# Optimization experiments

Measured on AMD Instinct MI355X. Metric: run time of the kernel, lower is better.

The kernel has to match this reference:

```python
import math
import jax, jax.numpy as jnp
from jax import lax

D_MODEL = 2048
BATCH = 1
SEQ = 16384
DEPTH = 2

ATT_HEADS = 8
ATT_QK_DIM = 64
ATT_V_DIM = 2 * ATT_QK_DIM
ATT_WIDTH = ATT_HEADS * ATT_V_DIM
Q_BLOCK = 128
ROPE_THETA = 500000.0
ROT_DIM = ATT_QK_DIM // 4
POOL_WINDOWS = (2, 4, 8, 16)
N_POOL = len(POOL_WINDOWS)
POOL_CH = 128
POOL_WIDTH = N_POOL * POOL_CH
SSM_GROUP_CH = 16
SSM_WIDTH = 512
SSM_GROUPS = SSM_WIDTH // SSM_GROUP_CH
SSM_STATE = 64
D_FF = 4 * D_MODEL
N_BRANCH = 3
DEEPNORM_ALPHA = (2.0 * DEPTH) ** 0.25
DEEPNORM_BETA = (8.0 * DEPTH) ** -0.25
LN_EPS = 1e-5

Q_COLS = ATT_HEADS * 2 * ATT_QK_DIM
K_COLS = ATT_HEADS * 2 * ATT_QK_DIM
V_COLS = ATT_HEADS * ATT_V_DIM
GATE_COLS = N_BRANCH * D_MODEL
IN_COLS = Q_COLS + K_COLS + V_COLS + POOL_WIDTH + SSM_WIDTH + GATE_COLS
SPLITS = [Q_COLS, Q_COLS + K_COLS, Q_COLS + K_COLS + V_COLS,
          Q_COLS + K_COLS + V_COLS + POOL_WIDTH,
          Q_COLS + K_COLS + V_COLS + POOL_WIDTH + SSM_WIDTH]


def layer_norm(x, g, b):
    xf = x.astype(jnp.float32)
    mu = jnp.mean(xf, axis=-1, keepdims=True)
    var = jnp.mean(jnp.square(xf - mu), axis=-1, keepdims=True)
    return ((xf - mu) * lax.rsqrt(var + LN_EPS)).astype(x.dtype) * g + b


def rotary_tables(positions):
    inv_freq = ROPE_THETA ** (-jnp.arange(0, ROT_DIM, 2, dtype=jnp.float32) / ROT_DIM)
    ang = positions.astype(jnp.float32)[..., None] * inv_freq
    return jnp.cos(ang)[:, :, None, None, :], jnp.sin(ang)[:, :, None, None, :]


def apply_partial_rotary(t, cos, sin):
    half = ROT_DIM // 2
    tr = t[..., :ROT_DIM].astype(jnp.float32)
    t1, t2 = tr[..., :half], tr[..., half:]
    rot = jnp.concatenate([t1 * cos - t2 * sin, t2 * cos + t1 * sin], axis=-1).astype(t.dtype)
    return jnp.concatenate([rot, t[..., ROT_DIM:]], axis=-1)


def diff_attention(q, k, v, lam):
    bsz, s = q.shape[0], q.shape[1]
    nb = s // Q_BLOCK
    scale = 1.0 / math.sqrt(ATT_QK_DIM)
    k1, k2 = k[..., 0, :], k[..., 1, :]
    qb1 = jnp.moveaxis(q[..., 0, :].reshape(bsz, nb, Q_BLOCK, ATT_HEADS, ATT_QK_DIM), 1, 0)
    qb2 = jnp.moveaxis(q[..., 1, :].reshape(bsz, nb, Q_BLOCK, ATT_HEADS, ATT_QK_DIM), 1, 0)
    kpos = jnp.arange(s)
    neg = jnp.finfo(jnp.float32).min

    def block(args):
        i, a1, a2 = args
        qpos = i * Q_BLOCK + jnp.arange(Q_BLOCK)
        mask = (kpos[None, :] <= qpos[:, None])[None, None]
        s1 = jnp.einsum('bqhd,bkhd->bhqk', a1, k1).astype(jnp.float32) * scale
        s2 = jnp.einsum('bqhd,bkhd->bhqk', a2, k2).astype(jnp.float32) * scale
        p1 = jax.nn.softmax(jnp.where(mask, s1, neg), axis=-1)
        p2 = jax.nn.softmax(jnp.where(mask, s2, neg), axis=-1)
        attn = (p1 - lam * p2).astype(v.dtype)
        return jnp.einsum('bhqk,bkhd->bqhd', attn, v)

    out = lax.map(block, (jnp.arange(nb), qb1, qb2))
    return jnp.moveaxis(out, 0, 1).reshape(bsz, s, ATT_HEADS, ATT_V_DIM)


def multiscale_pool(u, w_pool, pool_scale):
    bsz, s, _ = u.shape
    uf = u.astype(jnp.float32).reshape(bsz, s, N_POOL, POOL_CH)
    cs0 = jnp.concatenate([jnp.zeros((bsz, 1, N_POOL, POOL_CH), jnp.float32),
                           jnp.cumsum(uf, axis=1)], axis=1)
    t = jnp.arange(s)
    outs = []
    for g, w in enumerate(POOL_WINDOWS):
        lo = jnp.pad(cs0[:, :, g], ((0, 0), (w - 1, 0), (0, 0)))[:, :s]
        cnt = jnp.minimum(t + 1, w).astype(jnp.float32)[None, :, None]
        outs.append((cs0[:, 1:, g] - lo) / cnt - uf[:, :, g])
    pooled = jnp.stack(outs, axis=2).astype(u.dtype)
    mixed = jnp.einsum('bsgc,gcd->bsgd', pooled, w_pool)
    return mixed.reshape(bsz, s, POOL_WIDTH) * pool_scale


def s5_ssm(u, a_re, a_im, log_dt, b_re, b_im, c_re, c_im, d_skip):
    f32 = jnp.float32
    bsz, s, _ = u.shape
    uf = u.astype(f32).reshape(bsz, s, SSM_GROUPS, SSM_GROUP_CH)
    ar, ai = a_re.astype(f32), a_im.astype(f32)
    dt = jnp.exp(log_dt.astype(f32))[:, None]
    mag = jnp.exp(ar * dt)
    ab_re, ab_im = mag * jnp.cos(ai * dt), mag * jnp.sin(ai * dt)
    den = ar * ar + ai * ai
    nr, ni = ab_re - 1.0, ab_im
    f_re = (nr * ar + ni * ai) / den
    f_im = (ni * ar - nr * ai) / den
    br, bi = b_re.astype(f32), b_im.astype(f32)
    bb_re = f_re[..., None] * br - f_im[..., None] * bi
    bb_im = f_re[..., None] * bi + f_im[..., None] * br
    bu_re = jnp.einsum('bsgh,gph->bsgp', uf, bb_re)
    bu_im = jnp.einsum('bsgh,gph->bsgp', uf, bb_im)
    a_re_t = jnp.broadcast_to(ab_re, bu_re.shape)
    a_im_t = jnp.broadcast_to(ab_im, bu_im.shape)

    def combine(e1, e2):
        a1r, a1i, b1r, b1i = e1
        a2r, a2i, b2r, b2i = e2
        return (a2r * a1r - a2i * a1i, a2r * a1i + a2i * a1r,
                a2r * b1r - a2i * b1i + b2r, a2r * b1i + a2i * b1r + b2i)

    _, _, xr, xi = lax.associative_scan(combine, (a_re_t, a_im_t, bu_re, bu_im), axis=1)
    y = (jnp.einsum('bsgp,ghp->bsgh', xr, c_re.astype(f32))
         - jnp.einsum('bsgp,ghp->bsgh', xi, c_im.astype(f32))
         + d_skip.astype(f32).reshape(SSM_GROUPS, SSM_GROUP_CH) * uf)
    return y.reshape(bsz, s, SSM_WIDTH).astype(u.dtype)


def setup_inputs(seed: int = 0) -> dict:
    key = jax.random.key(seed)
    ks = jax.random.split(key, 32)
    L = DEPTH

    def nrm(k, shape, scale):
        return jax.random.normal(k, shape, jnp.float32) * scale

    n_idx = jnp.arange(SSM_STATE, dtype=jnp.float32)
    return {
        "x": nrm(ks[0], (BATCH, SEQ, D_MODEL), 1.0),
        "positions": jnp.broadcast_to(jnp.arange(SEQ, dtype=jnp.int32)[None, :], (BATCH, SEQ)),
        "ln_in_g": 1.0 + nrm(ks[1], (D_MODEL,), 0.02),
        "ln_in_b": nrm(ks[2], (D_MODEL,), 0.02),
        "w_in": nrm(ks[3], (L, D_MODEL, IN_COLS), D_MODEL ** -0.5),
        "b_gate": nrm(ks[4], (L, GATE_COLS), 0.02),
        "lam_q1": nrm(ks[5], (L, ATT_QK_DIM), 0.1),
        "lam_k1": nrm(ks[6], (L, ATT_QK_DIM), 0.1),
        "lam_q2": nrm(ks[7], (L, ATT_QK_DIM), 0.1),
        "lam_k2": nrm(ks[8], (L, ATT_QK_DIM), 0.1),
        "subln_g": 1.0 + nrm(ks[9], (L, ATT_V_DIM), 0.02),
        "pool_w": nrm(ks[10], (L, N_POOL, POOL_CH, POOL_CH), POOL_CH ** -0.5),
        "pool_scale": 1.0 + nrm(ks[11], (L, POOL_WIDTH), 0.02),
        "ssm_a_re": -0.5 * jnp.exp(nrm(ks[12], (L, SSM_GROUPS, SSM_STATE), 0.01)),
        "ssm_a_im": math.pi * n_idx + nrm(ks[13], (L, SSM_GROUPS, SSM_STATE), 0.01),
        "ssm_log_dt": jax.random.uniform(ks[14], (L, SSM_GROUPS), jnp.float32,
                                         math.log(1e-3), math.log(1e-1)),
        "ssm_b_re": nrm(ks[15], (L, SSM_GROUPS, SSM_STATE, SSM_GROUP_CH), (2.0 * SSM_GROUP_CH) ** -0.5),
        "ssm_b_im": nrm(ks[16], (L, SSM_GROUPS, SSM_STATE, SSM_GROUP_CH), (2.0 * SSM_GROUP_CH) ** -0.5),
        "ssm_c_re": nrm(ks[17], (L, SSM_GROUPS, SSM_GROUP_CH, SSM_STATE), 0.5),
        "ssm_c_im": nrm(ks[18], (L, SSM_GROUPS, SSM_GROUP_CH, SSM_STATE), 0.5),
        "ssm_d": nrm(ks[19], (L, SSM_WIDTH), 1.0),
        "glu_w": nrm(ks[20], (L, SSM_WIDTH, SSM_WIDTH), SSM_WIDTH ** -0.5),
        "glu_b": nrm(ks[21], (L, SSM_WIDTH), 0.02),
        "proj_attn": nrm(ks[22], (L, ATT_WIDTH, D_MODEL), ATT_WIDTH ** -0.5),
        "proj_pool": nrm(ks[23], (L, POOL_WIDTH, D_MODEL), POOL_WIDTH ** -0.5),
        "proj_ssm": nrm(ks[24], (L, SSM_WIDTH, D_MODEL), SSM_WIDTH ** -0.5),
        "w_out": nrm(ks[25], (L, D_MODEL, D_MODEL), DEEPNORM_BETA * D_MODEL ** -0.5),
        "ln1_g": 1.0 + nrm(ks[26], (L, D_MODEL), 0.02),
        "ln1_b": nrm(ks[27], (L, D_MODEL), 0.02),
        "w_up": nrm(ks[28], (L, D_MODEL, D_FF), D_MODEL ** -0.5),
        "w_down": nrm(ks[29], (L, D_FF, D_MODEL), DEEPNORM_BETA * D_FF ** -0.5),
        "ln2_g": 1.0 + nrm(ks[30], (L, D_MODEL), 0.02),
        "ln2_b": nrm(ks[31], (L, D_MODEL), 0.02),
    }


def reference(x, positions, ln_in_g, ln_in_b, w_in, b_gate, lam_q1, lam_k1, lam_q2, lam_k2,
              subln_g, pool_w, pool_scale, ssm_a_re, ssm_a_im, ssm_log_dt, ssm_b_re, ssm_b_im,
              ssm_c_re, ssm_c_im, ssm_d, glu_w, glu_b, proj_attn, proj_pool, proj_ssm, w_out,
              ln1_g, ln1_b, w_up, w_down, ln2_g, ln2_b):
    bsz, s, _ = x.shape
    h = layer_norm(x, ln_in_g, ln_in_b)
    cos, sin = rotary_tables(positions)
    for l in range(DEPTH):
        lam_init = 0.8 - 0.6 * math.exp(-0.3 * l)
        proj = h @ w_in[l]
        q, k, v, u_pool, u_ssm, g = jnp.split(proj, SPLITS, axis=-1)
        gates = jax.nn.sigmoid(g + b_gate[l]).reshape(bsz, s, N_BRANCH, D_MODEL)

        q = apply_partial_rotary(q.reshape(bsz, s, ATT_HEADS, 2, ATT_QK_DIM), cos, sin)
        k = apply_partial_rotary(k.reshape(bsz, s, ATT_HEADS, 2, ATT_QK_DIM), cos, sin)
        v = v.reshape(bsz, s, ATT_HEADS, ATT_V_DIM)
        f32 = jnp.float32
        lam = (jnp.exp(jnp.sum(lam_q1[l].astype(f32) * lam_k1[l].astype(f32)))
               - jnp.exp(jnp.sum(lam_q2[l].astype(f32) * lam_k2[l].astype(f32))) + lam_init)
        o = diff_attention(q, k, v, lam)
        of = o.astype(f32)
        o = (of * lax.rsqrt(jnp.mean(of * of, axis=-1, keepdims=True) + LN_EPS)).astype(x.dtype)
        y_attn = (o * subln_g[l] * (1.0 - lam_init)).reshape(bsz, s, ATT_WIDTH)

        y_pool = multiscale_pool(u_pool, pool_w[l], pool_scale[l])

        y_s = jax.nn.gelu(s5_ssm(u_ssm, ssm_a_re[l], ssm_a_im[l], ssm_log_dt[l], ssm_b_re[l],
                                 ssm_b_im[l], ssm_c_re[l], ssm_c_im[l], ssm_d[l]))
        y_ssm = y_s * jax.nn.sigmoid(y_s @ glu_w[l] + glu_b[l])

        merged = (gates[:, :, 0] * (y_attn @ proj_attn[l])
                  + gates[:, :, 1] * (y_pool @ proj_pool[l])
                  + gates[:, :, 2] * (y_ssm @ proj_ssm[l]))
        h = layer_norm(DEEPNORM_ALPHA * h + merged @ w_out[l], ln1_g[l], ln1_b[l])

        ff = jnp.square(jax.nn.relu(h @ w_up[l])) @ w_down[l]
        h = layer_norm(DEEPNORM_ALPHA * h + ff, ln2_g[l], ln2_b[l])
    return h
```

## Files before the change

kernel.hip:

```cpp
#include <hip/hip_runtime.h>
#include <hip/hip_cooperative_groups.h>
#include <hip/hip_bf16.h>
#include <cstdio>
#include <cstdint>
#include <cmath>
namespace cg = cooperative_groups;
namespace pg8 {
#define PG8_LAS __attribute__((address_space(3)))
typedef unsigned short bf16_t;
typedef short bf16x8 __attribute__((ext_vector_type(8)));
typedef float f32x4 __attribute__((ext_vector_type(4)));
typedef unsigned u32x4 __attribute__((ext_vector_type(4)));
constexpr int BM = 256, BK = 64, HALF = 128, HTB = HALF * BK * 2  , STAGE_BYTES = 8 * HTB, NXCD = 8, WGM = 8;

__host__ __device__ __forceinline__ int lds_byte(int r, int c) { const int st = (r >> 4) * 2 + (c >> 5), rr = r & 15, cc = c & 31, ob = rr * 64 + cc * 2; return st * 1024 + (ob ^ (((ob >> 9) & 1) << 5)); }
__host__ __device__ __forceinline__ void stage_rc(int b, int& R, int& C) { const int st = b / 1024, sb = b % 1024, swz = sb ^ (((sb >> 9) & 1) << 5); R = (st >> 1) * 16 + swz / 64; C = (st & 1) * 32 + (swz % 64) / 2; }
__host__ __device__ __forceinline__ int perm32(int rho) { const int n = rho >> 4, i = rho & 15; return 8 * (i >> 2) + 4 * n + (i & 3); }

struct Unit { int pm, pn; };
struct Gemm { const bf16_t* A; const bf16_t* Bt; int M, N, K; };

struct StaticOrder {
    int nM, nN, nwg, G, c;
    __host__ __device__ void init(int M, int N, int G_, int c_) { nM = M / BM; nN = N / BM; nwg = nM * nN; G = G_; c = c_; }
// ... 443 lines not shown
  DMA_K(0,0);DMA_V(0,0);DMA_K(1,SLOTB);
  bf16x8 qr[4];
  #pragma unroll
  for(int d0=0;d0<4;++d0)qr[d0]=*reinterpret_cast<const bf16x8*>(&Qw[(long)r32*DM+d0*16+hi*8]);
  float mhat=0.f,l_reg=0.f;f32x16 o[4];o[0]=f32x16{};o[1]=f32x16{};o[2]=f32x16{};o[3]=f32x16{};const f32x16 negm=f32x16{};
  const int qrel=wid*QBLK+r32;
  #define CMASK(P0,P1,t) do{int jb_=(t)-(NT-4); if(jb_>=0)cmask(P0,P1,jb_,qrel,hi);}while(0)
  bool resc=false;
  #define START(P0,P1) do{ const float rm=rowmax(P0,P1); resc=false; \
    { const float dl=rm; mhat=fadd_s(mhat,dl); \
      _Pragma("unroll") for(int r=0;r<16;++r){P0[r]=fsub_s(P0[r],dl);P1[r]=fsub_s(P1[r],dl);} \
      } \
    _Pragma("unroll") for(int r=0;r<16;++r)P0[r]=__builtin_amdgcn_exp2f(P0[r]); }while(0)
  #define RESC() do{ if(resc){ asm volatile("s_waitcnt lgkmcnt(0)":::"memory"); \
      _Pragma("unroll") for(int d_=0;d_<4;++d_) _Pragma("unroll") for(int r=0;r<16;++r)o[d_][r]*=wsf[crow(r,hi)]; } }while(0)
  f32x16 pA0,pA1,pB0,pB1;
  int sl_prev=0,sl_cur=0,sl_next=SLOTB;
  #define ROT() do{sl_prev=sl_cur;sl_cur=sl_next;sl_next=(sl_next==(NSLOT-1)*SLOTB)?0:sl_next+SLOTB;}while(0)
  DMA_K(2,2*SLOTB);
  WAIT_BAR(4);
  qkt(pA0,pA1,Kbase,qr,negm,r32,hi);asm volatile("s_nop 15\n\ts_nop 7":"+v"(pA0),"+v"(pA1));CMASK(pA0,pA1,0);
  START(pA0,pA1);
  _Pragma("unroll") for(int r=0;r<16;++r)pA1[r]=__builtin_amdgcn_exp2f(pA1[r]);
  WAIT_BAR(0);
  DMA_K(3,0);DMA_V(1,SLOTB);
  ROT();
  kload8(kf,kp0+sl_cur);
  WAIT_BAR(3);
  s16x4 vlo[8],vhi[8]; u32x4 pw0,pw1,pw2,pw3;
  #define PKW(P,B) cvtpk_s(P[B],P[B+1])
  #define PAF(k) __builtin_bit_cast(bf16x8,pw##k)
  #define VFR(i) (bf16x8){vlo[i][0],vlo[i][1],vlo[i][2],vlo[i][3],vhi[i][0],vhi[i][1],vhi[i][2],vhi[i][3]}
  #define PIN(x) asm volatile("":"+v"(x))
  #define MX3(a,b,c) __builtin_fmaxf(__builtin_fmaxf((a),(b)),(c))
  #define GAPA(MF,A0,A1,A2,A3,W0,W1,PW) do{ MF; sacc+=A0; sacc+=A1; sacc+=A2; sacc+=A3; PIN(sacc); W0; W1; PIN(PW); SBAR(); }while(0)
  #define EX(v) __builtin_amdgcn_exp2f(v)
  #define GAPB(MF,X,B) do{ MF; X[B]=EX(X[B]); X[B+1]=EX(X[B+1]); X[B+2]=EX(X[B+2]); X[B+3]=EX(X[B+3]); PIN(X); SBAR(); }while(0)
  #define VRD(i) do{ vlo[i]=vtr(vp_+(((i)>>2)*4096+((i)&3)*1024)); vhi[i]=vtr(vp_+(((i)>>2)*4096+((i)&3)*1024+512)); }while(0)
  #define VRD2(i) do{ vlo[i]=vtr(vp_+(8192+((i)>>2)*4096+((i)&3)*1024)); vhi[i]=vtr(vp_+(8192+((i)>>2)*4096+((i)&3)*1024+512)); SBAR(); }while(0)
  #define GAPB2(MF,X,B) do{ MF; X[B]=EX(X[B]-mhat); X[B+1]=EX(X[B+1]-mhat); PIN(X); SBAR(); }while(0)
  #define KRD(G,j) do{ if(G){ kload2(kf,kp0+sl_next,j); SBAR(); } }while(0)
  #define STEP(C0,C1,P0,P1,t,GK,GV,GL) do{ SBAR(); \
    const lds_cptr vp_=vp0+2*sl_prev; \
    VRD(0); SBAR(); float sacc=(P0[0]+P0[1]); \
    GAPA(C0=__builtin_amdgcn_mfma_f32_32x32x16_bf16(kf[0],qr[0],negm,0,0,0), P0[2],P0[3],P0[4],P0[5],     pw0[0]=PKW(P0,0), pw0[1]=PKW(P0,2), pw0); \
    VRD(4); SBAR(); GAPA(C1=__builtin_amdgcn_mfma_f32_32x32x16_bf16(kf[1],qr[0],negm,0,0,0), P0[6],P0[7],P0[8],P0[9],     pw0[2]=PKW(P0,4), pw0[3]=PKW(P0,6), pw0); \
    VRD(1); SBAR(); GAPA(C0=__builtin_amdgcn_mfma_f32_32x32x16_bf16(kf[2],qr[1],C0,0,0,0),   P0[10],P0[11],P0[12],P0[13], pw1[0]=PKW(P0,8), pw1[1]=PKW(P0,10), pw1); \
    VRD(5); SBAR(); GAPA(C1=__builtin_amdgcn_mfma_f32_32x32x16_bf16(kf[3],qr[1],C1,0,0,0),   P0[14],P0[15],P1[0],P1[1],   pw1[2]=PKW(P0,12),pw1[3]=PKW(P0,14), pw1); \
    VRD(2); SBAR(); GAPA(C0=__builtin_amdgcn_mfma_f32_32x32x16_bf16(kf[4],qr[2],C0,0,0,0),   P1[2],P1[3],P1[4],P1[5],     pw2[0]=PKW(P1,0), pw2[1]=PKW(P1,2), pw2); \
    VRD(6); SBAR(); GAPA(C1=__builtin_amdgcn_mfma_f32_32x32x16_bf16(kf[5],qr[2],C1,0,0,0),   P1[6],P1[7],P1[8],P1[9],     pw2[2]=PKW(P1,4), pw2[3]=PKW(P1,6), pw2); \
    VRD(3); SBAR(); GAPA(C0=__builtin_amdgcn_mfma_f32_32x32x16_bf16(kf[6],qr[3],C0,0,0,0),   P1[10],P1[11],P1[12],P1[13], pw3[0]=PKW(P1,8), pw3[1]=PKW(P1,10), pw3); \
    VRD(7); SBAR(); GAPA(C1=__builtin_amdgcn_mfma_f32_32x32x16_bf16(kf[7],qr[3],C1,0,0,0),   P1[14],P1[15],0.f,0.f,       pw3[2]=PKW(P1,12),pw3[3]=PKW(P1,14), pw3); \
    l_reg+=sacc; \
    if(GK){DMA_K((t)+3,sl_cur);} if(GV){DMA_V((t)+1,sl_next);} \
    CMASK(C0,C1,t); \
    { float a=MX3(C0[0],C0[1],C1[0]),b=MX3(C0[2],C0[3],C1[1]); a=MX3(a,C1[2],C1[3]); \
      _Pragma("unroll") for(int r=4;r<16;r+=4){a=MX3(a,C0[r],C0[r+1]);b=MX3(b,C0[r+2],C0[r+3]);a=MX3(a,C1[r],C1[r+1]);b=MX3(b,C1[r+2],C1[r+3]);} \
      float rm=__builtin_fmaxf(a,b); { auto rr=__builtin_amdgcn_permlane32_swap(__float_as_uint(rm),__float_as_uint(rm),false,false); rm=__builtin_fmaxf(__uint_as_float(rr[0]),__uint_as_float(rr[1])); } \
      resc=false; \
      if(__builtin_expect(__any(rm-mhat>(float)THRL),0)){ const float dl=__builtin_fmaxf(rm-mhat,0.f); mhat+=dl; \
        const float f=__builtin_amdgcn_exp2f(-dl); l_reg*=f; if(hi==0)wsf[r32]=f; resc=true; } } \
    SBAR(); \
    GAPB2(o[0]=__builtin_amdgcn_mfma_f32_32x32x16_bf16(PAF(0),VFR(0),o[0],0,0,0), C0,0); VRD2(0); \
    GAPB2(o[1]=__builtin_amdgcn_mfma_f32_32x32x16_bf16(PAF(0),VFR(4),o[1],0,0,0), C0,2); VRD2(4); \
    KRD(GL,0); GAPB2(o[0]=__builtin_amdgcn_mfma_f32_32x32x16_bf16(PAF(1),VFR(1),o[0],0,0,0), C0,4); VRD2(1); \
    KRD(GL,1); GAPB2(o[1]=__builtin_amdgcn_mfma_f32_32x32x16_bf16(PAF(1),VFR(5),o[1],0,0,0), C0,6); VRD2(5); \
    KRD(GL,2); GAPB2(o[0]=__builtin_amdgcn_mfma_f32_32x32x16_bf16(PAF(2),VFR(2),o[0],0,0,0), C0,8); VRD2(2); \
    KRD(GL,3); GAPB2(o[1]=__builtin_amdgcn_mfma_f32_32x32x16_bf16(PAF(2),VFR(6),o[1],0,0,0), C0,10); VRD2(6); \
    GAPB2(o[0]=__builtin_amdgcn_mfma_f32_32x32x16_bf16(PAF(3),VFR(3),o[0],0,0,0), C0,12); VRD2(3); \
    GAPB2(o[1]=__builtin_amdgcn_mfma_f32_32x32x16_bf16(PAF(3),VFR(7),o[1],0,0,0), C0,14); VRD2(7); \
    GAPB2(o[2]=__builtin_amdgcn_mfma_f32_32x32x16_bf16(PAF(0),VFR(0),o[2],0,0,0), C1,0); \
    GAPB2(o[3]=__builtin_amdgcn_mfma_f32_32x32x16_bf16(PAF(0),VFR(4),o[3],0,0,0), C1,2); \
    GAPB2(o[2]=__builtin_amdgcn_mfma_f32_32x32x16_bf16(PAF(1),VFR(1),o[2],0,0,0), C1,4); \
    GAPB2(o[3]=__builtin_amdgcn_mfma_f32_32x32x16_bf16(PAF(1),VFR(5),o[3],0,0,0), C1,6); \
    GAPB2(o[2]=__builtin_amdgcn_mfma_f32_32x32x16_bf16(PAF(2),VFR(2),o[2],0,0,0), C1,8); \
    GAPB2(o[3]=__builtin_amdgcn_mfma_f32_32x32x16_bf16(PAF(2),VFR(6),o[3],0,0,0), C1,10); \
    GAPB2(o[2]=__builtin_amdgcn_mfma_f32_32x32x16_bf16(PAF(3),VFR(3),o[2],0,0,0), C1,12); \
    GAPB2(o[3]=__builtin_amdgcn_mfma_f32_32x32x16_bf16(PAF(3),VFR(7),o[3],0,0,0), C1,14); \
    }while(0)
  int t=1;
  #undef CMASK
  #define CMASK(P0,P1,t) do{}while(0)
  for(;t+5<NT;t+=2){
    STEP(pB0,pB1,pA0,pA1,t,true,true,true);     WAIT_BAR(3); RESC(); ROT();
    STEP(pA0,pA1,pB0,pB1,t+1,true,true,true);   WAIT_BAR(3); RESC(); ROT();
  }
  #undef CMASK
  #define CMASK(P0,P1,t) do{int jb_=(t)-(NT-4); if(jb_>=0)cmask(P0,P1,jb_,qrel,hi);}while(0)
  #define ENDW(tt) do{ if((tt)+3<NT){WAIT_BAR(3);} else if((tt)+2<NT){WAIT_BAR(2);} else {WAIT_BAR(0);} }while(0)
  for(;t+1<NT;t+=2){
    STEP(pB0,pB1,pA0,pA1,t,(t+3<NT),(t+1<NT),(t+1<NT));       ENDW(t);   RESC(); ROT();
    STEP(pA0,pA1,pB0,pB1,t+1,(t+4<NT),(t+2<NT),(t+2<NT));     ENDW(t+1); RESC(); ROT();
  }
  STEP(pB0,pB1,pA0,pA1,NT-1,false,false,false); RESC();
  { float sacc=pB0[0]+pB0[1]; _Pragma("unroll") for(int r=2;r<16;++r)sacc+=pB0[r]; _Pragma("unroll") for(int r=0;r<16;++r)sacc+=pB1[r]; l_reg+=sacc;
    pw0=(u32x4){PKW(pB0,0),PKW(pB0,2),PKW(pB0,4),PKW(pB0,6)};pw1=(u32x4){PKW(pB0,8),PKW(pB0,10),PKW(pB0,12),PKW(pB0,14)};pw2=(u32x4){PKW(pB1,0),PKW(pB1,2),PKW(pB1,4),PKW(pB1,6)};pw3=(u32x4){PKW(pB1,8),PKW(pB1,10),PKW(pB1,12),PKW(pB1,14)};
    SBAR(); pv(o,vb0+2*sl_cur,PAF(0),PAF(1),PAF(2),PAF(3)); }
  #undef PKW
  #undef PAF
  #undef VFR
  #undef PIN
  #undef MX3
  #undef GAPA
  #undef GAPB
  #undef EX
  #undef VRD
  #undef KRD
  #undef VRD2
  #undef GAPB2
  #undef STEP
  #undef ENDW
  {auto rr=__builtin_amdgcn_permlane32_swap(__float_as_uint(l_reg),__float_as_uint(l_reg),false,false);l_reg=__uint_as_float(rr[0])+__uint_as_float(rr[1]);}
  if(hi==0)wsf[32+r32]=l_reg;asm volatile("s_waitcnt lgkmcnt(0)":::"memory");
  float rli[16];
  #pragma unroll
  for(int r=0;r<16;++r)rli[r]=__builtin_amdgcn_rcpf(wsf[32+crow(r,hi)]);
  bf16*Ow=O+(long)(q0+wid*QBLK)*DM+vcol;
  { bf16*stg=(bf16*)(shm+LDS_OST)+wid*4096;
    #pragma unroll
    for(int r=0;r<16;++r){const int orow=crow(r,hi);
      #pragma unroll
      for(int d0=0;d0<4;++d0)stg[orow*128+d0*32+r32]=__float2bfloat16(o[d0][r]*rli[r]);}
    asm volatile("s_waitcnt lgkmcnt(0)":::"memory");
    #pragma unroll
    for(int i=0;i<8;++i){const int row=i*4+(lane>>4),ch=lane&15; const u32x4 v=*(const u32x4*)(stg+row*128+ch*8); ATTN_STORE16(Ow+(long)row*DM+ch*8,v);} }
  asm volatile("s_waitcnt lgkmcnt(0)\n\ts_barrier":::"memory");
  #undef DMA_K
  #undef DMA_V
  #undef CMASK
  #undef START
  #undef RESC
  #undef ROT
}
constexpr int ATTN_LDS_BYTES=LDS_BYTES;
#undef SBAR
#undef WAIT_BAR
}
constexpr int S = 16384, DMODEL = 2048, DEPTH = 2, INC = 10240, DFF = 8192;
constexpr float LN_EPS = 1e-5f;
constexpr float DN_ALPHA = 1.4142135623730951f;
constexpr int NWAVES = 8, NTHREADS = 512;
constexpr int LDS_BYTES = 147456;
constexpr int NPH = 1 + 10 * DEPTH;
#ifndef MK_ONE_LAUNCH
#define MK_ONE_LAUNCH 1
#endif

typedef unsigned short bf16;
typedef unsigned v4u __attribute__((ext_vector_type(4)));
typedef unsigned v2u __attribute__((ext_vector_type(2)));
typedef float f32x4 __attribute__((ext_vector_type(4)));
#define LAS __attribute__((address_space(3)))

constexpr size_t MiB = 1u << 20;
constexpr size_t WS_WIN = 0, WS_WUP = 40 * MiB, WS_WDN = 72 * MiB, WS_WOUT = 104 * MiB, WS_PCAT = 112 * MiB, WS_GLU = 120 * MiB, WS_PBD = 120 * MiB + 512 * 1024,
                 WS_ROT = 121 * MiB, WS_CS = 122 * MiB, WS_HB = 128 * MiB, WS_Y = 192 * MiB, WS_Q = 288 * MiB, WS_K = 320 * MiB, WS_V = 352 * MiB,
                 WS_UP = 384 * MiB, WS_YS = WS_UP, WS_US = 400 * MiB, WS_POOLED = 416 * MiB, WS_G = 432 * MiB, WS_END = 624 * MiB,
                 WS_MERGED = WS_Q  , WS_HID = 288 * MiB  ;

__device__ __forceinline__ unsigned f2bf(float f) { unsigned u = __builtin_bit_cast(unsigned, f); return (u + 0x7fffu + ((u >> 16) & 1u)) >> 16; }
__device__ __forceinline__ unsigned pk2(float lo, float hi) { return f2bf(lo) | (f2bf(hi) << 16); }
__device__ __forceinline__ float bflo(unsigned w) { return __uint_as_float(w << 16); }
__device__ __forceinline__ float bfhi(unsigned w) { return __uint_as_float(w & 0xffff0000u); }
__device__ __forceinline__ float wave_sum(float v) {
#pragma unroll
    for (int o = 1; o < 64; o <<= 1) v += __shfl_xor(v, o);
    return v;
}

__device__ __forceinline__ void transpose_item(const float* W, int N, bf16* WT, int ldt, int koff, LAS float* scr, int item, int lane) {
    const int nblk = N / 64, kb = item / nblk, nb = item % nblk, k0 = 64 * kb, n0 = 64 * nb;
    const float* src = W + (size_t)k0 * N + n0 + lane;
#pragma unroll
    for (int h = 0; h < 2; ++h) {
        float tmp[32];
#pragma unroll
        for (int i = 0; i < 32; ++i) tmp[i] = src[(size_t)(32 * h + i) * N];
#pragma unroll
        for (int i = 0; i < 32; ++i) scr[(32 * h + i) * 65 + lane] = tmp[i];
    }
    asm volatile("s_waitcnt lgkmcnt(0)" ::: "memory");
    const int c = lane & 7;
#pragma unroll
    for (int j = 0; j < 8; ++j) { const int n = (lane >> 3) + 8 * j; const LAS float* s = scr + (8 * c) * 65 + n;
        v4u o; o.x = pk2(s[0 * 65], s[1 * 65]); o.y = pk2(s[2 * 65], s[3 * 65]); o.z = pk2(s[4 * 65], s[5 * 65]); o.w = pk2(s[6 * 65], s[7 * 65]);
        *(v4u*)(WT + (size_t)(n0 + n) * ldt + koff + k0 + 8 * c) = o; }
    asm volatile("s_waitcnt lgkmcnt(0)" ::: "memory");
}

struct Args { const void* in[33]; float* out; unsigned char* ws; int ph_lo, ph_hi; };

__device__ __forceinline__ void convert_weights(const Args& A, int l, LAS unsigned char* lds, int gw, int NGW, int wave, int lane, int gtid, int NT) {
    unsigned char* ws = A.ws;
    LAS float* scr = (LAS float*)(lds + wave * 16640);
    const float* w_in = (const float*)A.in[4] + (size_t)l * DMODEL * INC;
    const float* w_up = (const float*)A.in[29] + (size_t)l * DMODEL * DFF;
    const float* w_dn = (const float*)A.in[30] + (size_t)l * DFF * DMODEL;
    const float* w_out = (const float*)A.in[26] + (size_t)l * DMODEL * DMODEL;
    const float* p_at = (const float*)A.in[23] + (size_t)l * 1024 * DMODEL;
    const float* p_po = (const float*)A.in[24] + (size_t)l * 512 * DMODEL;
    const float* p_ss = (const float*)A.in[25] + (size_t)l * 512 * DMODEL;
    const float* glu = (const float*)A.in[21] + (size_t)l * 512 * 512;
    const float* pool_w = (const float*)A.in[11] + (size_t)l * 4 * 128 * 128;
    constexpr int I_IN = 32 * 160, I_UP = 32 * 128, I_DN = 128 * 32, I_OUT = 32 * 32, I_PA = 16 * 32, I_PP = 8 * 32, I_PS = 8 * 32, I_GL = 8 * 8;
    constexpr int NITEMS = I_IN + I_UP + I_DN + I_OUT + I_PA + I_PP + I_PS + I_GL;
    for (int it = gw; it < NITEMS; it += NGW) {
        int r = it;
        if (r < I_IN) { transpose_item(w_in, INC, (bf16*)(ws + WS_WIN), DMODEL, 0, scr, r, lane); continue; } r -= I_IN;
        if (r < I_UP) { transpose_item(w_up, DFF, (bf16*)(ws + WS_WUP), DMODEL, 0, scr, r, lane); continue; } r -= I_UP;
        if (r < I_DN) { transpose_item(w_dn, DMODEL, (bf16*)(ws + WS_WDN), DFF, 0, scr, r, lane); continue; } r -= I_DN;
        if (r < I_OUT) { transpose_item(w_out, DMODEL, (bf16*)(ws + WS_WOUT), DMODEL, 0, scr, r, lane); continue; } r -= I_OUT;
        if (r < I_PA) { transpose_item(p_at, DMODEL, (bf16*)(ws + WS_PCAT), DMODEL, 0, scr, r, lane); continue; } r -= I_PA;
        if (r < I_PP) { transpose_item(p_po, DMODEL, (bf16*)(ws + WS_PCAT), DMODEL, 1024, scr, r, lane); continue; } r -= I_PP;
        if (r < I_PS) { transpose_item(p_ss, DMODEL, (bf16*)(ws + WS_PCAT), DMODEL, 1536, scr, r, lane); continue; } r -= I_PS;
        transpose_item(glu, 512, (bf16*)(ws + WS_GLU), 512, 0, scr, r, lane);
    }
    bf16* pbd = (bf16*)(ws + WS_PBD);
    for (int idx = gtid; idx < 512 * 512; idx += NT) { const int n = idx >> 9, k = idx & 511; const int g = n >> 7;
        const float v = (g == (k >> 7)) ? pool_w[((size_t)g * 128 + (k & 127)) * 128 + (n & 127)] : 0.f; pbd[idx] = (bf16)f2bf(v); }
}

__device__ __forceinline__ void ln_rows_in(const float* src, const float* gam, const float* bet, bf16* dstb, int gw, int NGW, int lane) {
    for (int m = gw; m < S; m += NGW) {
        const f32x4* xr = (const f32x4*)(src + (size_t)m * DMODEL) + lane;
        f32x4 v[8]; float s = 0.f;
#pragma unroll
        for (int j = 0; j < 8; ++j) { v[j] = xr[64 * j]; s += (v[j].x + v[j].y) + (v[j].z + v[j].w); }
        const float mean = wave_sum(s) * (1.f / DMODEL); float s2 = 0.f;
#pragma unroll
        for (int j = 0; j < 8; ++j) { v[j] = v[j] - mean; s2 += (v[j].x * v[j].x + v[j].y * v[j].y) + (v[j].z * v[j].z + v[j].w * v[j].w); }
        const float rstd = 1.f / sqrtf(wave_sum(s2) * (1.f / DMODEL) + LN_EPS);
        v2u* ob = (v2u*)(dstb + (size_t)m * DMODEL) + lane;
#pragma unroll
        for (int j = 0; j < 8; ++j) { const f32x4 gg = ((const f32x4*)gam)[lane + 64 * j], bb = ((const f32x4*)bet)[lane + 64 * j];
            const f32x4 o = v[j] * rstd * gg + bb; v2u w; w.x = pk2(o.x, o.y); w.y = pk2(o.z, o.w); ob[64 * j] = w; }
    }
}
template <bool FINAL>
__device__ __forceinline__ void ln_rows_bf(bf16* hb, const float* gam, const float* bet, float* outf, int gw, int NGW, int lane) {
    for (int m = gw; m < S; m += NGW) {
        v4u* xr = (v4u*)(hb + (size_t)m * DMODEL) + lane;
        float v[32]; float s = 0.f;
#pragma unroll
        for (int j = 0; j < 4; ++j) { const v4u a = xr[64 * j];
            v[8 * j + 0] = bflo(a.x); v[8 * j + 1] = bfhi(a.x); v[8 * j + 2] = bflo(a.y); v[8 * j + 3] = bfhi(a.y); v[8 * j + 4] = bflo(a.z); v[8 * j + 5] = bfhi(a.z); v[8 * j + 6] = bflo(a.w); v[8 * j + 7] = bfhi(a.w); }
#pragma unroll
        for (int i = 0; i < 32; ++i) s += v[i];
        const float mean = wave_sum(s) * (1.f / DMODEL); float s2 = 0.f;
#pragma unroll
        for (int i = 0; i < 32; ++i) { v[i] -= mean; s2 += v[i] * v[i]; }
        const float rstd = 1.f / sqrtf(wave_sum(s2) * (1.f / DMODEL) + LN_EPS);
#pragma unroll
        for (int j = 0; j < 4; ++j) {
            const int c0 = lane * 8 + 512 * j;
            const f32x4 g0 = *(const f32x4*)(gam + c0), g1 = *(const f32x4*)(gam + c0 + 4), b0 = *(const f32x4*)(bet + c0), b1 = *(const f32x4*)(bet + c0 + 4);
            f32x4 o0, o1;
#pragma unroll
            for (int i = 0; i < 4; ++i) { o0[i] = v[8 * j + i] * rstd * g0[i] + b0[i]; o1[i] = v[8 * j + 4 + i] * rstd * g1[i] + b1[i]; }
            if (FINAL) { f32x4* op = (f32x4*)(outf + (size_t)m * DMODEL + c0); op[0] = o0; op[1] = o1; }
            else { v4u w; w.x = pk2(o0[0], o0[1]); w.y = pk2(o0[2], o0[3]); w.z = pk2(o1[0], o1[1]); w.w = pk2(o1[2], o1[3]); xr[64 * j] = w; }
        }
    }
}

__device__ __forceinline__ void pool_means(const bf16* UP, bf16* PO, int gtid, int NT) {
    for (int idx = gtid; idx < S * 64; idx += NT) {
        const int t = idx >> 6, ch = idx & 63, g = ch >> 4, w = 2 << g, cnt = (t + 1 < w) ? t + 1 : w;
        const bf16* p = UP + (size_t)t * 512 + ch * 8;
        const v4u c0 = *(const v4u*)p;
        float a[8] = {bflo(c0.x), bfhi(c0.x), bflo(c0.y), bfhi(c0.y), bflo(c0.z), bfhi(c0.z), bflo(c0.w), bfhi(c0.w)};
        float cur[8];
#pragma unroll
        for (int i = 0; i < 8; ++i) cur[i] = a[i];
        for (int k = 1; k < cnt; ++k) { const v4u q = *(const v4u*)(p - (size_t)k * 512);
            a[0] += bflo(q.x); a[1] += bfhi(q.x); a[2] += bflo(q.y); a[3] += bfhi(q.y); a[4] += bflo(q.z); a[5] += bfhi(q.z); a[6] += bflo(q.w); a[7] += bfhi(q.w); }
        const float inv = 1.0f / (float)cnt;
        v4u o; o.x = pk2(a[0] * inv - cur[0], a[1] * inv - cur[1]); o.y = pk2(a[2] * inv - cur[2], a[3] * inv - cur[3]);
        o.z = pk2(a[4] * inv - cur[4], a[5] * inv - cur[5]); o.w = pk2(a[6] * inv - cur[6], a[7] * inv - cur[7]);
        *(v4u*)(PO + (size_t)t * 512 + ch * 8) = o;
    }
}

__device__ __forceinline__ void attn_combine(bf16* Y, const bf16* O1, const bf16* O2, const float* subg, float lam, float lam_init, int gw, int NGW, int lane) {
    float gs[16];
#pragma unroll
    for (int i = 0; i < 16; ++i) gs[i] = subg[(lane & 7) * 16 + i] * (1.0f - lam_init);
    for (int m = gw; m < S; m += NGW) {
        v4u* yp = (v4u*)(Y + (size_t)m * 2048 + lane * 16); const v4u* ip = (const v4u*)(O1 + (size_t)m * 1024 + lane * 16); const v4u* op = (const v4u*)(O2 + (size_t)m * 1024 + lane * 16);
        const v4u a0 = ip[0], a1 = ip[1], b0 = op[0], b1 = op[1];
        const unsigned aw[8] = {a0.x, a0.y, a0.z, a0.w, a1.x, a1.y, a1.z, a1.w}, bw[8] = {b0.x, b0.y, b0.z, b0.w, b1.x, b1.y, b1.z, b1.w};
        float o[16]; float ss = 0.f;
#pragma unroll
        for (int i = 0; i < 8; ++i) { o[2 * i] = bflo(aw[i]) - lam * bflo(bw[i]); o[2 * i + 1] = bfhi(aw[i]) - lam * bfhi(bw[i]); ss += o[2 * i] * o[2 * i] + o[2 * i + 1] * o[2 * i + 1]; }
        ss += __shfl_xor(ss, 1); ss += __shfl_xor(ss, 2); ss += __shfl_xor(ss, 4);
        const float r = 1.0f / sqrtf(ss * (1.0f / 128.0f) + LN_EPS);
        unsigned w[8];
#pragma unroll
        for (int i = 0; i < 8; ++i) w[i] = pk2(o[2 * i] * r * gs[2 * i], o[2 * i + 1] * r * gs[2 * i + 1]);
        yp[0] = (v4u){w[0], w[1], w[2], w[3]}; yp[1] = (v4u){w[4], w[5], w[6], w[7]};
    }
}

struct SsmP { const float *a_re, *a_im, *log_dt, *b_re, *b_im, *c_re, *c_im, *d; };
template <bool PASSB>
__device__ __forceinline__ void ssm_pass(const SsmP P, const bf16* US, float* CS, bf16* YS, int gw, int NGW, int lane) {
    typedef float f32x2 __attribute__((ext_vector_type(2)));
    for (int it = gw; it < 64 * 32; it += NGW) {
        const int g = it & 31, sc = it >> 5, gp = g * 64 + lane;
        const float are = P.a_re[gp], aim = P.a_im[gp], dt = expf(P.log_dt[g]);
        const float mag = expf(are * dt); float sn, cs; sincosf(aim * dt, &sn, &cs);
        const float abr = mag * cs, abi = mag * sn;
        const float den = are * are + aim * aim, nr0 = abr - 1.0f, ni0 = abi;
        const float fre = (nr0 * are + ni0 * aim) / den, fim = (ni0 * are - nr0 * aim) / den;
        float Bre[16], Bim[16];
#pragma unroll
        for (int q = 0; q < 4; ++q) { const f32x4 r = ((const f32x4*)(P.b_re + (size_t)gp * 16))[q], i = ((const f32x4*)(P.b_im + (size_t)gp * 16))[q];
#pragma unroll
            for (int k = 0; k < 4; ++k) { Bre[4 * q + k] = fre * r[k] - fim * i[k]; Bim[4 * q + k] = fre * i[k] + fim * r[k]; } }
        float xr = 0.f, xi = 0.f;
        float Cre[16], Cim[16]; float dsk = 0.f;
        if (PASSB) {
            float aLr = abr, aLi = abi;
#pragma unroll
            for (int q = 0; q < 8; ++q) { const float n_ = aLr * aLr - aLi * aLi; aLi = 2.0f * aLr * aLi; aLr = n_; }
            const f32x2* csp = (const f32x2*)CS + g * 64 + lane;
#pragma unroll 4
            for (int cc = 0; cc < sc; ++cc) { const f32x2 s = csp[(size_t)cc * 2048]; const float n_ = aLr * xr - aLi * xi + s.x; xi = aLr * xi + aLi * xr + s.y; xr = n_; }
#pragma unroll
            for (int h = 0; h < 16; ++h) { Cre[h] = P.c_re[(size_t)(g * 16 + h) * 64 + lane]; Cim[h] = P.c_im[(size_t)(g * 16 + h) * 64 + lane]; }
            dsk = P.d[g * 16 + (lane & 15)];
        }
#define SSM_STEP(j) do { float bur = 0.f, bui = 0.f; \
            _Pragma("unroll") for (int d_ = 0; d_ < 8; ++d_) { const unsigned w_ = (unsigned)__builtin_amdgcn_readlane((int)ur[d_], (j)); const float lo_ = bflo(w_), hi_ = bfhi(w_); \
                bur += Bre[2 * d_] * lo_ + Bre[2 * d_ + 1] * hi_; bui += Bim[2 * d_] * lo_ + Bim[2 * d_ + 1] * hi_; } \
            const float nr_ = abr * xr - abi * xi + bur; xi = abr * xi + abi * xr + bui; xr = nr_; } while (0)
        const v4u* up = (const v4u*)(US + (size_t)(sc * 256 + lane) * 512 + g * 16);
        v4u ua = up[0], ub = up[1];
#pragma unroll 1
        for (int ck = 0; ck < 4; ++ck) {
            const int t0 = sc * 256 + ck * 64;
            const unsigned ur[8] = {ua.x, ua.y, ua.z, ua.w, ub.x, ub.y, ub.z, ub.w};
            if (ck < 3) { ua = up[(size_t)(ck + 1) * 64 * 64]; ub = up[(size_t)(ck + 1) * 64 * 64 + 1]; }
            if (!PASSB) {
                for (int j = 0; j < 64; ++j) SSM_STEP(j);
            } else {
                const int tk = lane >> 4, hh = lane & 15;
                for (int jj = 0; jj < 16; ++jj) {
                    float v[64];
#pragma unroll
                    for (int k = 0; k < 4; ++k) { SSM_STEP(4 * jj + k);
#pragma unroll
                        for (int h = 0; h < 16; ++h) v[k * 16 + h] = Cre[h] * xr - Cim[h] * xi; }
#pragma unroll
                    for (int s = 0; s < 6; ++s) { const int m = 32 >> s; const bool hi_half = (lane & m) != 0;
#pragma unroll
                        for (int i = 0; i < m; ++i) { const float snd = hi_half ? v[i] : v[i + m]; const float kp = hi_half ? v[i + m] : v[i]; v[i] = kp + __shfl_xor(snd, m); } }
                    const size_t off = (size_t)(t0 + 4 * jj + tk) * 512 + g * 16 + hh;
                    const float uval = __uint_as_float((unsigned)US[off] << 16);
                    const float y = v[0] + dsk * uval;
                    const float ys = 0.5f * y * (1.0f + tanhf(0.7978845608028654f * (y + 0.044715f * y * y * y)));
                    YS[off] = (bf16)f2bf(ys);
                }
            }
        }
        if (!PASSB) ((f32x2*)CS)[(size_t)(sc * 32 + g) * 64 + lane] = (f32x2){xr, xi};
#undef SSM_STEP
    }
}

#define WSP(T, off) ((T*)(args.ws + (off)))
__device__ __forceinline__ SsmP ssm_params(const Args& args, int l) {
    return SsmP{(const float*)args.in[13] + l * 2048, (const float*)args.in[14] + l * 2048, (const float*)args.in[15] + l * 32, (const float*)args.in[16] + (size_t)l * 32768,
                (const float*)args.in[17] + (size_t)l * 32768, (const float*)args.in[18] + (size_t)l * 32768, (const float*)args.in[19] + (size_t)l * 32768, (const float*)args.in[20] + l * 512};
}
__global__ void __launch_bounds__(NTHREADS, 2) fwd_kernel(Args args) {
    extern __shared__ __attribute__((aligned(16))) unsigned char lds_raw[];
    LAS unsigned char* lds = (LAS unsigned char*)lds_raw;
    const int lo = args.ph_lo, hi = args.ph_hi;
#define IN(k) (lo <= (k) && (k) < hi)
#define SEAM(k) do { if ((k) + 1 < hi) cg::this_grid().sync(); } while (0)
#define IDS() int tid = threadIdx.x; asm volatile("" : "+v"(tid)); const int lane = tid & 63, wave = __builtin_amdgcn_readfirstlane(tid >> 6); const int G = gridDim.x, bx = blockIdx.x, vcu = (G % 8 == 0) ? (bx % 8) * (G / 8) + bx / 8 : bx; \
              const int gw = vcu * NWAVES + wave, NGW = G * NWAVES, gtid = bx * NTHREADS + tid, NT = G * NTHREADS; (void)gw; (void)NGW; (void)gtid; (void)NT; (void)lane; (void)wave; (void)vcu;

    if (IN(0)) {
        IDS();
        const int* pos = (const int*)args.in[1]; float* ROT = WSP(float, WS_ROT);
        for (int idx = gtid; idx < S * 8; idx += NT) { const int t = idx >> 3, i = idx & 7;
            const float inv = powf(500000.0f, -(float)(2 * i) / 16.0f), ang = (float)pos[t] * inv;
            ROT[t * 16 + i] = cosf(ang); ROT[t * 16 + 8 + i] = sinf(ang); }
        ln_rows_in((const float*)args.in[0], (const float*)args.in[2], (const float*)args.in[3], WSP(bf16, WS_HB), gw, NGW, lane);
        convert_weights(args, 0, lds, gw, NGW, wave, lane, gtid, NT);
        SEAM(0);
    }
#pragma unroll 1
    for (int l = 0; l < DEPTH; ++l) {
        const int pb = 1 + 10 * l;
        if (IN(pb + 0)) {
            const int G = gridDim.x, bx = blockIdx.x;
            pg8::Gemm g{WSP(bf16, WS_HB), WSP(const bf16, WS_WIN), S, INC, DMODEL}; pg8::StaticOrder So; So.init(S, INC, G, bx);
            pg8::EpiInProj E{WSP(bf16, WS_Q), WSP(bf16, WS_K), WSP(bf16, WS_V), WSP(bf16, WS_UP), WSP(bf16, WS_US), WSP(bf16, WS_G), (const float*)args.in[5] + (size_t)l * 6144, WSP(float, WS_ROT)};
            pg8::gemm_phase<pg8::EpiInProj, pg8::StaticOrder, pg8::NoHook, true, true>(lds, g, So, E, pg8::NoHook{});
            SEAM(pb + 0);
        }
        if (IN(pb + 1)) {
            { IDS();
              ssm_pass<false>(ssm_params(args, l), WSP(bf16, WS_US), WSP(float, WS_CS), WSP(bf16, WS_YS), gw, NGW, lane);
              pool_means(WSP(bf16, WS_UP), WSP(bf16, WS_POOLED), gtid, NT); }
            __syncthreads();
            const int G = gridDim.x, bx = blockIdx.x, vcu = (G % 8 == 0) ? (bx % 8) * (G / 8) + bx / 8 : bx;
            for (int u = vcu; u < 1024; u += G) {
                const int i = u >> 8, v = u & 255, vh = v >> 4, s = v & 15, qb = 16 * i + ((i & 1) ? 15 - s : s);
                const int head = vh >> 1, comp = vh & 1, qcol = head * 128 + comp * 64, vcol = head * 128;
                attn_body::attn_unit<8>(qcol, vcol, qb, WSP(const attn_body::bf16, WS_Q), WSP(const attn_body::bf16, WS_K), WSP(const attn_body::bf16, WS_V),
                                        (attn_body::bf16*)args.out + (comp ? (size_t)S * 1024 : 0), (char*)lds_raw);
            }
            SEAM(pb + 1);
        }
        if (IN(pb + 2)) {
            IDS();
            ssm_pass<true>(ssm_params(args, l), WSP(bf16, WS_US), WSP(float, WS_CS), WSP(bf16, WS_YS), gw, NGW, lane);
            const float lam_init = 0.8f - 0.6f * expf(-0.3f * (float)l);
            const float p1 = ((const float*)args.in[6])[l * 64 + lane] * ((const float*)args.in[7])[l * 64 + lane], p2 = ((const float*)args.in[8])[l * 64 + lane] * ((const float*)args.in[9])[l * 64 + lane];
            const float lam = expf(wave_sum(p1)) - expf(wave_sum(p2)) + lam_init;
            attn_combine(WSP(bf16, WS_Y), (const bf16*)args.out, (const bf16*)args.out + (size_t)S * 1024, (const float*)args.in[10] + l * 128, lam, lam_init, gw, NGW, lane);
            SEAM(pb + 2);
        }
        if (IN(pb + 3)) {
            const int G = gridDim.x, bx = blockIdx.x;
            {
                pg8::Gemm g{WSP(bf16, WS_YS), WSP(const bf16, WS_GLU), S, 512, 512}; pg8::StaticOrder So; So.init(S, 512, G, bx);
                pg8::EpiGen<1> E{WSP(bf16, WS_Y) + 1536, 2048, (const float*)args.in[22] + l * 512, WSP(bf16, WS_YS), 512};
                pg8::gemm_phase<pg8::EpiGen<1>, pg8::StaticOrder, pg8::NoHook, true, true>(lds, g, So, E, pg8::NoHook{});
            }
            {
                pg8::Gemm g{WSP(bf16, WS_POOLED), WSP(const bf16, WS_PBD), S, 512, 512}; pg8::StaticOrder So; So.init(S, 512, G, (bx + G / 2) % G);
                pg8::EpiGen<0> E{WSP(bf16, WS_Y) + 1024, 2048, (const float*)args.in[12] + l * 512, nullptr, 0};
                pg8::gemm_phase<pg8::EpiGen<0>, pg8::StaticOrder, pg8::NoHook, true, true>(lds, g, So, E, pg8::NoHook{});
            }
            SEAM(pb + 3);
        }
        if (IN(pb + 4)) {
            const int G = gridDim.x, bx = blockIdx.x;
            pg8::Gemm g{WSP(bf16, WS_Y), WSP(const bf16, WS_PCAT), S, DMODEL, DMODEL}; pg8::StaticOrder So; So.init(S, DMODEL, G, bx);
            pg8::EpiGen<2> E{WSP(bf16, WS_MERGED), 2048, nullptr, WSP(bf16, WS_G) + 4096, 6144};
            pg8::gemm_phase<pg8::EpiGen<2>, pg8::StaticOrder, pg8::HookMerged, true, true>(lds, g, So, E, pg8::HookMerged{WSP(bf16, WS_G)});
            SEAM(pb + 4);
        }
        if (IN(pb + 5)) {
            const int G = gridDim.x, bx = blockIdx.x;
            pg8::Gemm g{WSP(bf16, WS_MERGED), WSP(const bf16, WS_WOUT), S, DMODEL, DMODEL}; pg8::StaticOrder So; So.init(S, DMODEL, G, bx);
            pg8::EpiResid E{WSP(bf16, WS_HB), DMODEL, DN_ALPHA};
            pg8::gemm_phase<pg8::EpiResid, pg8::StaticOrder, pg8::NoHook, true, true>(lds, g, So, E, pg8::NoHook{});
            SEAM(pb + 5);
        }
        if (IN(pb + 6)) {
            IDS();
            ln_rows_bf<false>(WSP(bf16, WS_HB), (const float*)args.in[27] + l * DMODEL, (const float*)args.in[28] + l * DMODEL, nullptr, gw, NGW, lane);
            SEAM(pb + 6);
        }
        if (IN(pb + 7)) {
            const int G = gridDim.x, bx = blockIdx.x;
            pg8::Gemm g{WSP(bf16, WS_HB), WSP(const bf16, WS_WUP), S, DFF, DMODEL}; pg8::StaticOrder So; So.init(S, DFF, G, bx);
            pg8::EpiGen<3> E{WSP(bf16, WS_HID), DFF, nullptr, nullptr, 0};
            pg8::gemm_phase<pg8::EpiGen<3>, pg8::StaticOrder, pg8::NoHook, true, true>(lds, g, So, E, pg8::NoHook{});
            SEAM(pb + 7);
        }
        if (IN(pb + 8)) {
            const int G = gridDim.x, bx = blockIdx.x;
            pg8::Gemm g{WSP(bf16, WS_HID), WSP(const bf16, WS_WDN), S, DMODEL, DFF}; pg8::StaticOrder So; So.init(S, DMODEL, G, bx);
            pg8::EpiResid E{WSP(bf16, WS_HB), DMODEL, DN_ALPHA};
            pg8::gemm_phase<pg8::EpiResid, pg8::StaticOrder, pg8::NoHook, true, true>(lds, g, So, E, pg8::NoHook{});
            SEAM(pb + 8);
        }
        if (IN(pb + 9)) {
            IDS();
            if (l + 1 < DEPTH) ln_rows_bf<false>(WSP(bf16, WS_HB), (const float*)args.in[31] + l * DMODEL, (const float*)args.in[32] + l * DMODEL, nullptr, gw, NGW, lane);
            else ln_rows_bf<true>(WSP(bf16, WS_HB), (const float*)args.in[31] + l * DMODEL, (const float*)args.in[32] + l * DMODEL, args.out, gw, NGW, lane);
            if (l + 1 < DEPTH) convert_weights(args, l + 1, lds, gw, NGW, wave, lane, gtid, NT);
            SEAM(pb + 9);
        }
    }
#undef IN
#undef SEAM
#undef IDS
}

extern "C" void kernel_launch(void* const* d_in, const int* in_sizes, int n_in, void* d_out, int out_size, void* d_ws, size_t ws_size, hipStream_t stream) {
    static int grid = 0;
    if (grid == 0) {
        if (n_in != 33 || out_size != S * DMODEL || ws_size < WS_END) { fprintf(stderr, "kernel_launch: unexpected problem (n_in %d, out %d, ws %zu < %zu)\n", n_in, out_size, ws_size, (size_t)WS_END); grid = -1; return; }
        int dev = 0, cus = 0, per_cu = 0;
        hipGetDevice(&dev); hipDeviceGetAttribute(&cus, hipDeviceAttributeMultiprocessorCount, dev);
        hipFuncSetAttribute((const void*)fwd_kernel, hipFuncAttributeMaxDynamicSharedMemorySize, LDS_BYTES);
        hipOccupancyMaxActiveBlocksPerMultiprocessor(&per_cu, (const void*)fwd_kernel, NTHREADS, LDS_BYTES);
        (void)hipGetLastError();
        if (per_cu < 1) { fprintf(stderr, "kernel_launch: occupancy query returned %d\n", per_cu); per_cu = 1; }
        grid = cus;
        if (grid > 256) grid = 256;
    }
    if (grid < 0) return;
    Args a{};
    for (int i = 0; i < 33; ++i) a.in[i] = d_in[i];
    a.out = (float*)d_out; a.ws = (unsigned char*)d_ws;
#if MK_ONE_LAUNCH
    a.ph_lo = 0; a.ph_hi = NPH;
    void* kargs[] = {&a};
    hipError_t e = hipLaunchCooperativeKernel((const void*)fwd_kernel, dim3(grid), dim3(NTHREADS), kargs, LDS_BYTES, stream);
    if (e != hipSuccess) fprintf(stderr, "cooperative launch failed: %s (grid %d)\n", hipGetErrorString(e), grid);
#else
    for (int ph = 0; ph < NPH; ++ph) { a.ph_lo = ph; a.ph_hi = ph + 1; hipLaunchKernelGGL(fwd_kernel, dim3(grid), dim3(NTHREADS), LDS_BYTES, stream, a); }
#endif
}
```

Baseline: 6.743 ms.

## Use MFMA for SSM input and output projections in second scan pass

Rewrites the second SSM pass so the B·u input projection and the C·state readout run as bf16 16x16x32 MFMA ops, staged through per-wave LDS scratch. Previously these were per-lane scalar loops with a butterfly shuffle reduction. The first pass keeps the old scalar path under a renamed function. This cuts ALU and shuffle work, but B, C and the state now pass through bf16, which lowers precision, and each wave uses more LDS.

```diff
diff --git a/kernel.hip b/kernel.hip
--- a/kernel.hip
+++ b/kernel.hip
@@ -769,8 +769,101 @@
 }
 
 struct SsmP { const float *a_re, *a_im, *log_dt, *b_re, *b_im, *c_re, *c_im, *d; };
+constexpr int SSM_WAVE_LDS = 14592;
+typedef short bf16x8s __attribute__((ext_vector_type(8)));
+__device__ __forceinline__ bf16x8s pack8(const float (&v)[8]) {
+    v4u w; w.x = pg8::cvt_pk_bf16(v[0], v[1]); w.y = pg8::cvt_pk_bf16(v[2], v[3]); w.z = pg8::cvt_pk_bf16(v[4], v[5]); w.w = pg8::cvt_pk_bf16(v[6], v[7]);
+    return __builtin_bit_cast(bf16x8s, w);
+}
 template <bool PASSB>
-__device__ __forceinline__ void ssm_pass(const SsmP P, const bf16* US, float* CS, bf16* YS, int gw, int NGW, int lane) {
+__device__ __forceinline__ void ssm_pass(const SsmP P, const bf16* US, float* CS, bf16* YS, LAS unsigned char* wl, int gw, int NGW, int lane) {
+    typedef float f32x2 __attribute__((ext_vector_type(2)));
+    LAS float* BuS = (LAS float*)wl; LAS unsigned short* Xs = (LAS unsigned short*)(wl + 10240);
+    const int j16 = lane & 15, q4 = lane >> 4;
+    for (int it = gw; it < 64 * 32; it += NGW) {
+        const int g = it & 31, sc = it >> 5, gp = g * 64 + lane;
+        const float are = P.a_re[gp], aim = P.a_im[gp], dt = expf(P.log_dt[g]);
+        const float mag = expf(are * dt); float sn, cs; sincosf(aim * dt, &sn, &cs);
+        const float abr = mag * cs, abi = mag * sn;
+        const float den = are * are + aim * aim, nr0 = abr - 1.0f, ni0 = abi;
+        const float fre = (nr0 * are + ni0 * aim) / den, fim = (ni0 * are - nr0 * aim) / den;
+        bf16x8s Bf[8];
+#pragma unroll
+        for (int nb = 0; nb < 4; ++nb) {
+            const float fr_ = __shfl(fre, 16 * nb + j16), fi_ = __shfl(fim, 16 * nb + j16);
+            float re[8], im[8];
+            if (q4 < 2) {
+                const f32x4* br = (const f32x4*)(P.b_re + (size_t)(g * 64 + 16 * nb + j16) * 16 + 8 * q4); const f32x4* bi = (const f32x4*)(P.b_im + (size_t)(g * 64 + 16 * nb + j16) * 16 + 8 * q4);
+                const f32x4 r0 = br[0], r1 = br[1], i0 = bi[0], i1 = bi[1];
+#pragma unroll
+                for (int e = 0; e < 4; ++e) { re[e] = fr_ * r0[e] - fi_ * i0[e]; im[e] = fr_ * i0[e] + fi_ * r0[e]; re[4 + e] = fr_ * r1[e] - fi_ * i1[e]; im[4 + e] = fr_ * i1[e] + fi_ * r1[e]; }
+            } else {
+#pragma unroll
+                for (int e = 0; e < 8; ++e) { re[e] = 0.f; im[e] = 0.f; }
+            }
+            Bf[nb] = pack8(re); Bf[4 + nb] = pack8(im);
+        }
+        float xr = 0.f, xi = 0.f;
+        bf16x8s Cf[4]; float dsk = 0.f;
+        if (PASSB) {
+            float aLr = abr, aLi = abi;
+#pragma unroll
+            for (int q = 0; q < 8; ++q) { const float n_ = aLr * aLr - aLi * aLi; aLi = 2.0f * aLr * aLi; aLr = n_; }
+            const f32x2* csp = (const f32x2*)CS + g * 64 + lane;
+#pragma unroll 4
+            for (int cc = 0; cc < sc; ++cc) { const f32x2 s = csp[(size_t)cc * 2048]; const float n_ = aLr * xr - aLi * xi + s.x; xi = aLr * xi + aLi * xr + s.y; xr = n_; }
+#pragma unroll
+            for (int mm = 0; mm < 4; ++mm) {
+                const float* cp = ((mm < 2) ? P.c_re : P.c_im) + (size_t)(g * 16 + j16) * 64 + (mm & 1) * 32 + q4 * 8; const float sg = (mm < 2) ? 1.0f : -1.0f;
+                const f32x4 c0 = ((const f32x4*)cp)[0], c1 = ((const f32x4*)cp)[1];
+                const float cv[8] = {sg * c0[0], sg * c0[1], sg * c0[2], sg * c0[3], sg * c1[0], sg * c1[1], sg * c1[2], sg * c1[3]};
+                Cf[mm] = pack8(cv);
+            }
+            dsk = P.d[g * 16 + j16];
+        }
+#pragma unroll 1
+        for (int tb = 0; tb < 16; ++tb) {
+            const int t0 = sc * 256 + tb * 16;
+            v4u uw = {0u, 0u, 0u, 0u};
+            if (q4 < 2) uw = *(const v4u*)(US + (size_t)(t0 + j16) * 512 + g * 16 + 8 * q4);
+            const bf16x8s uf = __builtin_bit_cast(bf16x8s, uw);
+#pragma unroll
+            for (int nb = 0; nb < 8; ++nb) {
+                const f32x4 d = __builtin_amdgcn_mfma_f32_16x16x32_bf16(uf, Bf[nb], (f32x4){0.f, 0.f, 0.f, 0.f}, 0, 0, 0);
+                *(LAS f32x4*)(BuS + ((nb >> 2) * 64 + 16 * (nb & 3) + j16) * 20 + 4 * q4) = d;
+            }
+            asm volatile("s_waitcnt lgkmcnt(0)" ::: "memory");
+            f32x4 br[4], bi[4];
+#pragma unroll
+            for (int c = 0; c < 4; ++c) { br[c] = *(const LAS f32x4*)(BuS + lane * 20 + 4 * c); bi[c] = *(const LAS f32x4*)(BuS + (64 + lane) * 20 + 4 * c); }
+            asm volatile("s_waitcnt lgkmcnt(0)" ::: "memory");
+#pragma unroll
+            for (int k = 0; k < 16; ++k) {
+                const float nr_ = abr * xr - abi * xi + br[k >> 2][k & 3]; xi = abr * xi + abi * xr + bi[k >> 2][k & 3]; xr = nr_;
+                if (PASSB) { const unsigned w = pg8::cvt_pk_bf16(xr, xi); Xs[k * 136 + lane] = (unsigned short)w; Xs[k * 136 + 64 + lane] = (unsigned short)(w >> 16); }
+            }
+            if (PASSB) {
+                asm volatile("s_waitcnt lgkmcnt(0)" ::: "memory");
+                f32x4 y4 = {0.f, 0.f, 0.f, 0.f};
+#pragma unroll
+                for (int mm = 0; mm < 4; ++mm) { const bf16x8s xf = *(const LAS bf16x8s*)(Xs + j16 * 136 + mm * 32 + q4 * 8); y4 = __builtin_amdgcn_mfma_f32_16x16x32_bf16(xf, Cf[mm], y4, 0, 0, 0); }
+                asm volatile("s_waitcnt lgkmcnt(0)" ::: "memory");
+#pragma unroll
+                for (int r = 0; r < 4; ++r) {
+                    const size_t off = (size_t)(t0 + 4 * q4 + r) * 512 + g * 16 + j16;
+                    const float uval = __uint_as_float((unsigned)US[off] << 16);
+                    const float y = y4[r] + dsk * uval;
+                    const float ys = 0.5f * y * (1.0f + tanhf(0.7978845608028654f * (y + 0.044715f * y * y * y)));
+                    YS[off] = (bf16)f2bf(ys);
+                }
+            }
+        }
+        if (!PASSB) ((f32x2*)CS)[(size_t)(sc * 32 + g) * 64 + lane] = (f32x2){xr, xi};
+    }
+}
+
+template <bool PASSB>
+__device__ __forceinline__ void ssm_pass_old(const SsmP P, const bf16* US, float* CS, bf16* YS, int gw, int NGW, int lane) {
     typedef float f32x2 __attribute__((ext_vector_type(2)));
     for (int it = gw; it < 64 * 32; it += NGW) {
         const int g = it & 31, sc = it >> 5, gp = g * 64 + lane;
@@ -835,6 +928,7 @@
     }
 }
 
+
 #define WSP(T, off) ((T*)(args.ws + (off)))
 __device__ __forceinline__ SsmP ssm_params(const Args& args, int l) {
     return SsmP{(const float*)args.in[13] + l * 2048, (const float*)args.in[14] + l * 2048, (const float*)args.in[15] + l * 32, (const float*)args.in[16] + (size_t)l * 32768,
@@ -871,7 +965,7 @@
         }
         if (IN(pb + 1)) {
             { IDS();
-              ssm_pass<false>(ssm_params(args, l), WSP(bf16, WS_US), WSP(float, WS_CS), WSP(bf16, WS_YS), gw, NGW, lane);
+              ssm_pass_old<false>(ssm_params(args, l), WSP(bf16, WS_US), WSP(float, WS_CS), WSP(bf16, WS_YS), gw, NGW, lane);
               pool_means(WSP(bf16, WS_UP), WSP(bf16, WS_POOLED), gtid, NT); }
             __syncthreads();
             const int G = gridDim.x, bx = blockIdx.x, vcu = (G % 8 == 0) ? (bx % 8) * (G / 8) + bx / 8 : bx;
@@ -885,7 +979,7 @@
         }
         if (IN(pb + 2)) {
             IDS();
-            ssm_pass<true>(ssm_params(args, l), WSP(bf16, WS_US), WSP(float, WS_CS), WSP(bf16, WS_YS), gw, NGW, lane);
+            ssm_pass<true>(ssm_params(args, l), WSP(bf16, WS_US), WSP(float, WS_CS), WSP(bf16, WS_YS), lds + wave * SSM_WAVE_LDS, gw, NGW, lane);
             const float lam_init = 0.8f - 0.6f * expf(-0.3f * (float)l);
             const float p1 = ((const float*)args.in[6])[l * 64 + lane] * ((const float*)args.in[7])[l * 64 + lane], p2 = ((const float*)args.in[8])[l * 64 + lane] * ((const float*)args.in[9])[l * 64 + lane];
             const float lam = expf(wave_sum(p1)) - expf(wave_sum(p2)) + lam_init;
```

Result: faster. 6.325 ms (-6.2%).
